# Kernel tuning notes

Hardware: AMD Instinct MI355X
Metric: run time of the kernel (lower is better)

## Reference

```python
import math
import jax
import jax.numpy as jnp
from jax import lax


D_MODEL = 1024
BATCH = 2
SEQ = 16384
DEPTH = 4

GRID_W = 64
CTX_LEN = 256
N_MIXERS = 3
D_FF = 4 * D_MODEL
NORM_EPS = 1e-6

DN_K_HEADS = 8
DN_V_HEADS = 16
DN_HEAD_K = 128
DN_HEAD_V = 128
DN_GROUP = DN_V_HEADS // DN_K_HEADS
DN_K_DIM = DN_K_HEADS * DN_HEAD_K
DN_V_DIM = DN_V_HEADS * DN_HEAD_V
DN_QKV_DIM = 2 * DN_K_DIM + DN_V_DIM
DN_IN_DIM = DN_QKV_DIM + DN_V_DIM + 4 * DN_V_HEADS
SHORT_CONV = 5
DN_CHUNK = 64

GLA_HEADS = 4
GLA_K_DIM = D_MODEL // 2
GLA_V_DIM = D_MODEL
GLA_HEAD_K = GLA_K_DIM // GLA_HEADS
GLA_HEAD_V = GLA_V_DIM // GLA_HEADS
GLA_GATE_RANK = 16
GLA_GATE_NORMALIZER = 16.0
GLA_IN_DIM = 2 * GLA_K_DIM + 2 * GLA_V_DIM + 2 * GLA_GATE_RANK
GLA_CHUNK = 64

ATTN_Q_HEADS = 8
ATTN_KV_HEADS = 2
ATTN_HEAD_DIM = 128
ATTN_GROUP = ATTN_Q_HEADS // ATTN_KV_HEADS
ATTN_Q_DIM = ATTN_Q_HEADS * ATTN_HEAD_DIM
ATTN_KV_DIM = ATTN_KV_HEADS * ATTN_HEAD_DIM
ATTN_IN_DIM = ATTN_Q_DIM + 2 * ATTN_KV_DIM
Q_BLOCK = 128
ROPE_THETA = 10000.0


F32 = jnp.float32


def rms_norm(x, g):
    xf = x.astype(F32)
    y = xf * lax.rsqrt(jnp.mean(xf * xf, axis=-1, keepdims=True) + NORM_EPS)
    return (y * g.astype(F32)).astype(x.dtype)


def l2_normalize(x):
    xf = x.astype(F32)
    return xf * lax.rsqrt(jnp.sum(xf * xf, axis=-1, keepdims=True) + NORM_EPS)


def modulate(h, shift, scale):
    return h * (1.0 + scale) + shift


def squared_relu_ffn(h, w1, w2):
    return jnp.square(jax.nn.relu(h @ w1)) @ w2


def short_conv(u, w):
    n = u.shape[1]
    pad = SHORT_CONV // 2
    up = jnp.pad(u, ((0, 0), (pad, pad), (0, 0)))
    out = up[:, 0:n] * w[:, 0]
    for tap in range(1, SHORT_CONV):
        out = out + up[:, tap:tap + n] * w[:, tap]
    return out


def to_chunks(t, chunk):
    b, h, n = t.shape[:3]
    t = t.reshape((b, h, n // chunk, chunk) + t.shape[3:])
    return jnp.moveaxis(t, 2, 0)


def from_chunks(t):
    t = jnp.moveaxis(t, 0, 2)
    b, h, nc, chunk = t.shape[:4]
    return t.reshape((b, h, nc * chunk) + t.shape[4:])


def time_flip(t):
    return jnp.flip(t, axis=2)


def identity(t):
    return t


def axial_rope_tables(n_rows):
    row = jnp.repeat(jnp.arange(n_rows), GRID_W).astype(F32)
    col = jnp.tile(jnp.arange(GRID_W), n_rows).astype(F32)
    axis_dim = ATTN_HEAD_DIM // 2
    inv_freq = jnp.power(ROPE_THETA, -jnp.arange(0, axis_dim, 2, dtype=F32) / axis_dim)
    ang_row = row[:, None] * inv_freq
    ang_col = col[:, None] * inv_freq
    return jnp.cos(ang_row), jnp.sin(ang_row), jnp.cos(ang_col), jnp.sin(ang_col)


def rotate_pairs(x, cos, sin):
    x1, x2 = jnp.split(x, 2, axis=-1)
    cs, sn = cos[:, None, :], sin[:, None, :]
    return jnp.concatenate([x1 * cs - x2 * sn, x1 * sn + x2 * cs], axis=-1)


def apply_axial_rope(x, tables):
    cos_r, sin_r, cos_c, sin_c = tables
    xf = x.astype(F32)
    half = ATTN_HEAD_DIM // 2
    y = jnp.concatenate([rotate_pairs(xf[..., :half], cos_r, sin_r),
                         rotate_pairs(xf[..., half:], cos_c, sin_c)], axis=-1)
    return y.astype(x.dtype)


def gated_delta_rule(q, k, v, g, beta, state):
    c = DN_CHUNK
    tri = jnp.tril(jnp.ones((c, c), dtype=bool))
    strict = jnp.tril(jnp.ones((c, c), dtype=bool), -1)
    eye = jnp.eye(c, dtype=F32)

    def step(s, xs):
        qc, kc, vc, gc, bc = xs
        qc = jnp.repeat(qc, DN_GROUP, axis=1)
        kc = jnp.repeat(kc, DN_GROUP, axis=1)
        gcum = jnp.cumsum(gc, axis=-1)
        decay = jnp.exp(jnp.where(tri, gcum[..., :, None] - gcum[..., None, :], -jnp.inf))
        kk = jnp.einsum('bhid,bhjd->bhij', kc, kc)
        m = jnp.where(strict, bc[..., :, None] * kk * decay, 0.0)
        rhs = jnp.concatenate([vc * bc[..., None], kc * (bc * jnp.exp(gcum))[..., None]], axis=-1)
        sol = lax.linalg.triangular_solve(eye + m, rhs, left_side=True, lower=True, unit_diagonal=True)
        u, w = sol[..., :DN_HEAD_V], sol[..., DN_HEAD_V:]
        v_new = u - jnp.einsum('bhid,bhdv->bhiv', w, s)
        a_qk = jnp.einsum('bhid,bhjd->bhij', qc, kc) * decay
        o = (jnp.einsum('bhid,bhdv->bhiv', qc * jnp.exp(gcum)[..., None], s)
             + jnp.einsum('bhij,bhjv->bhiv', a_qk, v_new))
        tail = jnp.exp(gcum[..., -1:] - gcum)
        s = (s * jnp.exp(gcum[..., -1])[..., None, None]
             + jnp.einsum('bhjd,bhjv->bhdv', kc * tail[..., None], v_new))
        return s, o

    xs = (to_chunks(q, c), to_chunks(k, c), to_chunks(v, c), to_chunks(g, c), to_chunks(beta, c))
    state, o = lax.scan(step, state, xs)
    return from_chunks(o), state


def gla_rule(q, k, v, gk, state):
    c = GLA_CHUNK
    tri = jnp.tril(jnp.ones((c, c), dtype=bool))[:, :, None]

    def step(s, xs):
        qc, kc, vc, gc = xs
        bcum = jnp.cumsum(gc, axis=-2)
        rel = jnp.exp(jnp.where(tri, bcum[..., :, None, :] - bcum[..., None, :, :], -jnp.inf))
        a_qk = jnp.einsum('bhid,bhjd,bhijd->bhij', qc, kc, rel)
        o = (jnp.einsum('bhij,bhjv->bhiv', a_qk, vc)
             + jnp.einsum('bhid,bhdv->bhiv', qc * jnp.exp(bcum), s))
        last = bcum[..., -1:, :]
        s = (s * jnp.exp(last[..., 0, :])[..., None]
             + jnp.einsum('bhjd,bhjv->bhdv', kc * jnp.exp(last - bcum), vc))
        return s, o

    xs = (to_chunks(q, c), to_chunks(k, c), to_chunks(v, c), to_chunks(gk, c))
    state, o = lax.scan(step, state, xs)
    return from_chunks(o), state


def deltanet_mixer(hx, hc, w_in, conv_w, a_log, dt_bias, norm_g, w_out, with_ctx_out):
    def project(h):
        bsz, n, _ = h.shape
        p = h @ w_in
        qkv = jax.nn.silu(short_conv(p[..., :DN_QKV_DIM], conv_w))
        z = p[..., DN_QKV_DIM:DN_QKV_DIM + DN_V_DIM]
        ab = p[..., DN_QKV_DIM + DN_V_DIM:].astype(F32)
        q = l2_normalize(qkv[..., :DN_K_DIM].reshape(bsz, n, DN_K_HEADS, DN_HEAD_K)) * DN_HEAD_K ** -0.5
        k = l2_normalize(qkv[..., DN_K_DIM:2 * DN_K_DIM].reshape(bsz, n, DN_K_HEADS, DN_HEAD_K))
        v = qkv[..., 2 * DN_K_DIM:].reshape(bsz, n, DN_V_HEADS, DN_HEAD_V).astype(F32)
        a = ab[..., :2 * DN_V_HEADS].reshape(bsz, n, 2, DN_V_HEADS)
        b = ab[..., 2 * DN_V_HEADS:].reshape(bsz, n, 2, DN_V_HEADS)
        g = -jnp.exp(a_log.astype(F32)) * jax.nn.softplus(a + dt_bias.astype(F32))
        beta = jax.nn.sigmoid(b)
        return (jnp.swapaxes(q, 1, 2), jnp.swapaxes(k, 1, 2), jnp.swapaxes(v, 1, 2),
                jnp.moveaxis(g, 1, -1), jnp.moveaxis(beta, 1, -1), z)

    qx, kx, vx, gx, bx, zx = project(hx)
    qc, kc, vc, gc, bc, zc = project(hc)
    bsz = hx.shape[0]
    out_x, out_c = [], []
    for d in range(2):
        flip = time_flip if d == 1 else identity
        state0 = jnp.zeros((bsz, DN_V_HEADS, DN_HEAD_K, DN_HEAD_V), F32)
        oc, state_c = gated_delta_rule(flip(qc), flip(kc), flip(vc), flip(gc[:, d]), flip(bc[:, d]), state0)
        ox, _ = gated_delta_rule(flip(qx), flip(kx), flip(vx), flip(gx[:, d]), flip(bx[:, d]), state_c)
        out_x.append(flip(ox))
        out_c.append(flip(oc))

    def readout(o, z):
        bsz_, n = z.shape[:2]
        o = rms_norm(jnp.swapaxes(o, 1, 2), norm_g)
        o = o * jax.nn.silu(z.reshape(bsz_, n, DN_V_HEADS, DN_HEAD_V).astype(F32))
        return o.reshape(bsz_, n, DN_V_DIM).astype(z.dtype) @ w_out

    yx = readout(out_x[0] + out_x[1], zx)
    yc = readout(out_c[0] + out_c[1], zc) if with_ctx_out else None
    return yx, yc


def gla_mixer(hx, hc, w_in, gate_w2, gate_b2, norm_g, w_out, with_ctx_out):
    def project(h):
        bsz, n, _ = h.shape
        p = h @ w_in
        q = p[..., :GLA_K_DIM].reshape(bsz, n, GLA_HEADS, GLA_HEAD_K).astype(F32) * GLA_HEAD_K ** -0.5
        k = p[..., GLA_K_DIM:2 * GLA_K_DIM].reshape(bsz, n, GLA_HEADS, GLA_HEAD_K).astype(F32)
        v = p[..., 2 * GLA_K_DIM:2 * GLA_K_DIM + GLA_V_DIM].reshape(bsz, n, GLA_HEADS, GLA_HEAD_V).astype(F32)
        gate = p[..., 2 * GLA_K_DIM + GLA_V_DIM:2 * GLA_K_DIM + 2 * GLA_V_DIM]
        low = p[..., 2 * GLA_K_DIM + 2 * GLA_V_DIM:].reshape(bsz, n, 2, GLA_GATE_RANK)
        logits = jnp.einsum('btdr,drk->btdk', low, gate_w2) + gate_b2
        gk = jax.nn.log_sigmoid(logits.astype(F32)) / GLA_GATE_NORMALIZER
        gk = gk.reshape(bsz, n, 2, GLA_HEADS, GLA_HEAD_K).transpose(0, 2, 3, 1, 4)
        return jnp.swapaxes(q, 1, 2), jnp.swapaxes(k, 1, 2), jnp.swapaxes(v, 1, 2), gk, gate

    qx, kx, vx, gx, zx = project(hx)
    qc, kc, vc, gc, zc = project(hc)
    bsz = hx.shape[0]
    out_x, out_c = [], []
    for d in range(2):
        flip = time_flip if d == 1 else identity
        state0 = jnp.zeros((bsz, GLA_HEADS, GLA_HEAD_K, GLA_HEAD_V), F32)
        oc, state_c = gla_rule(flip(qc), flip(kc), flip(vc), flip(gc[:, d]), state0)
        ox, _ = gla_rule(flip(qx), flip(kx), flip(vx), flip(gx[:, d]), state_c)
        out_x.append(flip(ox))
        out_c.append(flip(oc))

    def readout(o, z):
        bsz_, n = z.shape[:2]
        o = rms_norm(jnp.swapaxes(o, 1, 2), norm_g)
        o = o * jax.nn.silu(z.reshape(bsz_, n, GLA_HEADS, GLA_HEAD_V).astype(F32))
        return o.reshape(bsz_, n, GLA_V_DIM).astype(z.dtype) @ w_out

    yx = readout(out_x[0] + out_x[1], zx)
    yc = readout(out_c[0] + out_c[1], zc) if with_ctx_out else None
    return yx, yc


def attention_mixer(hx, hc, w_in, q_norm_g, k_norm_g, w_out, rope, with_ctx_out):
    def project(h):
        bsz, n, _ = h.shape
# ... rest of the reference not shown
```

## Files before the change

kernel.hip:

```cpp
#include <hip/hip_runtime.h>
#include <hip/hip_bf16.h>
#include <hip/hip_cooperative_groups.h>
#include <cstdio>
#include <cstdint>
namespace cg = cooperative_groups;
__device__ __forceinline__ int opaque_tid() { int t = threadIdx.x; asm volatile("" : "+v"(t)); return t; }
namespace pg8 {
#define PG8_LAS __attribute__((address_space(3)))
typedef unsigned short bf16_t;
typedef short bf16x8 __attribute__((ext_vector_type(8)));
typedef float f32x4 __attribute__((ext_vector_type(4)));
typedef unsigned u32x4 __attribute__((ext_vector_type(4)));
constexpr int BM = 256, BK = 64, HALF = 128, HTB = HALF * BK * 2  , STAGE_BYTES = 8 * HTB, NXCD = 8, WGM = 8;

__host__ __device__ __forceinline__ int lds_byte(int r, int c) { const int st = (r >> 4) * 2 + (c >> 5), rr = r & 15, cc = c & 31, ob = rr * 64 + cc * 2; return st * 1024 + (ob ^ (((ob >> 9) & 1) << 5)); }
__host__ __device__ __forceinline__ void stage_rc(int b, int& R, int& C) { const int st = b / 1024, sb = b % 1024, swz = sb ^ (((sb >> 9) & 1) << 5); R = (st >> 1) * 16 + swz / 64; C = (st & 1) * 32 + (swz % 64) / 2; }
__host__ __device__ __forceinline__ int perm32(int rho) { const int n = rho >> 4, i = rho & 15; return 8 * (i >> 2) + 4 * n + (i & 3); }

struct Unit { int pm, pn; };
struct Gemm { const bf16_t* A; const bf16_t* Bt; int M, N, K; };

struct StaticOrder {
    int nM, nN, nwg, G, c;
    __host__ __device__ void init(int M, int N, int G_, int c_) { nM = M / BM; nN = N / BM; nwg = nM * nN; G = G_; c = c_; }
// ... 313 lines not shown
  SWAIT(); SWRITE(1, SO); __syncthreads();
  for (int j = 1; j + 1 < NT; j += 2) {
    SBAR(); qkt(pB0, pB1, (bf16*)((char*)K_lds + SHM_K), qr, r32, hi);
    finishSM(pA0, pA1, alA, l_reg, pa0, pa1, pa2, pa3); SBAR();
    SLOAD(SO, (j + SDEPTH) * KVBLK); SBAR();
    pv_d0(o, vb0, pa0, pa1, pa2, pa3); partialSM(pB0, pB1, m_reg, mnB, alB);
    __syncthreads(); SWAIT(); SWRITE(0, SE);
    RESC(alB); __syncthreads();
    SBAR(); qkt(pA0, pA1, K_lds, qr, r32, hi);
    finishSM(pB0, pB1, alB, l_reg, pa0, pa1, pa2, pa3); SBAR();
    if (SDEPTH == 1 || j + 3 < NT) SLOAD(SE, (j + 1 + SDEPTH) * KVBLK); SBAR();
    pv_d0(o, vb0 + (int)SHM_V, pa0, pa1, pa2, pa3); partialSM(pA0, pA1, m_reg, mnA, alA);
    __syncthreads(); SWAIT(); SWRITE(1, SO);
    RESC(alA); __syncthreads();
  }
  SBAR(); qkt(pB0, pB1, (bf16*)((char*)K_lds + SHM_K), qr, r32, hi);
  finishSM(pA0, pA1, alA, l_reg, pa0, pa1, pa2, pa3); SBAR();
  pv_d0(o, vb0, pa0, pa1, pa2, pa3); partialSM(pB0, pB1, m_reg, mnB, alB);
  __syncthreads(); RESC(alB);
  finishSM(pB0, pB1, alB, l_reg, pa0, pa1, pa2, pa3); SBAR();
  pv_d0(o, vb0 + (int)SHM_V, pa0, pa1, pa2, pa3);
  if (hi == 0) li_l[r32] = l_reg; asm volatile("s_waitcnt lgkmcnt(0)" ::: "memory");
  float rli[16];
#pragma unroll
  for (int r = 0; r < 16; ++r) rli[r] = __builtin_amdgcn_rcpf(li_l[crow(r, hi)]);
  bf16* Ow = Ob + (long)(wid * QBLK) * LDO;
#pragma unroll
  for (int r = 0; r < 16; ++r) { int orow = crow(r, hi);
    for (int d0 = 0; d0 < 4; ++d0) Ow[(long)orow * LDO + d0 * 32 + r32] = __float2bfloat16(o[d0][r] * rli[r]); }
#undef SLOAD
#undef SWRITE
#undef SWAIT
#undef RESC
}

}
#define LAS __attribute__((address_space(3)))
typedef unsigned short bf16_t;
typedef short bf16x8 __attribute__((ext_vector_type(8)));
typedef short s16x4 __attribute__((ext_vector_type(4)));
typedef float f32x4 __attribute__((ext_vector_type(4)));
typedef float f32x16 __attribute__((ext_vector_type(16)));
typedef unsigned u32x4 __attribute__((ext_vector_type(4)));
typedef unsigned u32x2 __attribute__((ext_vector_type(2)));
using pg8::cvtpk_s; using pg8::bf_lo; using pg8::bf_hi; using pg8::silu_f;

constexpr int DM = 1024, SEQ = 16384, CTXL = 256, NLAT = 2 * SEQ, MROWS = NLAT + 2 * CTXL, DFF = 4096;
constexpr float EPS = 1e-6f;
constexpr size_t MiB = 1u << 20;
constexpr size_t WS_BAR = 512 * 1024, WS_BAR_BYTES = 16384;
constexpr size_t WS_MOD = 0, WS_CTX = 1 * MiB, WS_WT = 4 * MiB, WS_H = 41 * MiB, WS_AB = 106 * MiB, WS_RSTD = 115 * MiB, WS_P = 118 * MiB, WS_O = 378 * MiB, WS_END = 508 * MiB;
constexpr size_t WT_A = WS_WT, WT_Z = WS_WT + 9 * MiB, WT_O = WS_WT + 13 * MiB, WT_1 = WS_WT + 17 * MiB, WT_2 = WS_WT + 25 * MiB;
constexpr size_t WS_QM = 313 * MiB, WS_KM = 378 * MiB, WS_OGLA = 443 * MiB, WS_AQ = 41 * MiB, WS_EL = 74 * MiB;
constexpr size_t WS_TP = 4 * MiB, WS_HALO = 378 * MiB;
constexpr size_t WS_QR = 216 * MiB, WS_KR = 281 * MiB, WS_VR = 298 * MiB;
constexpr int SKV = SEQ + CTXL;
constexpr int LDS_BYTES = 155648;
enum { OP_MOD, OP_PREP, OP_GEMM_IN, OP_DNSCAN, OP_DNREDO, OP_GEMM_Z, OP_GEMM_OUT, OP_NORM2, OP_FFN1, OP_FFN2, OP_GLAPREP, OP_GLASCAN, OP_GLAGATE, OP_QKROPE, OP_ATTN, OP_DNHALO, OP_DNCONV, OP_DNT };

struct Args { const float* in[25]; float* out; unsigned char* ws; int ph_lo, ph_hi; };

__device__ __forceinline__ float wave_sum(float v) {
#pragma unroll
    for (int o = 1; o < 64; o <<= 1) v += __shfl_xor(v, o);
    return v;
}
__device__ __forceinline__ float softplus_f(float x) { return x > 20.f ? x : log1pf(__expf(x)); }
__device__ __forceinline__ float logsigmoid_f(float x) { return fminf(x, 0.f) - log1pf(__expf(-fabsf(x))); }
__device__ __forceinline__ bf16_t f2bf(float f) { return (bf16_t)(cvtpk_s(f, 0.f) & 0xffffu); }
__device__ __forceinline__ float bf2f(bf16_t v) { return __builtin_bit_cast(float, (unsigned)v << 16); }

__device__ __forceinline__ void transpose_item(const float* W, int ldw, int c0, int ncols, int K, bf16_t* WT, int row_off, LAS float* scr, int item, int lane) {
    const int nblk = ncols / 32, kb = item / nblk, nb = item % nblk, k0 = 64 * kb, n0 = 32 * nb;
    {
        const int kr = lane >> 3, n4 = 4 * (lane & 7); f32x4 v[8];
#pragma unroll
        for (int i = 0; i < 8; ++i) v[i] = *(const f32x4*)(W + (size_t)(k0 + kr + 8 * i) * ldw + c0 + n0 + n4);
#pragma unroll
        for (int i = 0; i < 8; ++i) { LAS float* d = scr + (kr + 8 * i) * 33 + n4; d[0] = v[i][0]; d[1] = v[i][1]; d[2] = v[i][2]; d[3] = v[i][3]; }
    }
    asm volatile("s_waitcnt lgkmcnt(0)" ::: "memory");
    const int c = lane & 7;
#pragma unroll
    for (int j = 0; j < 4; ++j) { const int n = (lane >> 3) + 8 * j; const LAS float* s = scr + (8 * c) * 33 + n;
        u32x4 o; o.x = cvtpk_s(s[0 * 33], s[1 * 33]); o.y = cvtpk_s(s[2 * 33], s[3 * 33]); o.z = cvtpk_s(s[4 * 33], s[5 * 33]); o.w = cvtpk_s(s[6 * 33], s[7 * 33]);
        *(u32x4*)(WT + (size_t)(row_off + n0 + n) * K + k0 + 8 * c) = o; }
    asm volatile("s_waitcnt lgkmcnt(0)" ::: "memory");
}
__device__ __forceinline__ void transpose_mat(const float* W, int ldw, int c0, int ncols, int K, bf16_t* WT, int row_off, LAS float* scr, int gw, int NGW, int lane) {
    const int nitems = (K / 64) * (ncols / 32);
    for (int it = gw; it < nitems; it += NGW) transpose_item(W, ldw, c0, ncols, K, WT, row_off, scr, it, lane);
}
__device__ __forceinline__ void normmod_rows(const float* xl, const float* xc, const float* g, const float* modl, int sidx, bf16_t* H, int gw, int NGW, int lane) {
    for (int row0 = gw; row0 < MROWS; row0 += 2 * NGW) {
        const int row1 = row0 + NGW; const bool has1 = row1 < MROWS; const int rows[2] = {row0, has1 ? row1 : row0};
        f32x4 v[2][4]; float ss[2] = {0.f, 0.f};
#pragma unroll
        for (int q = 0; q < 2; ++q) { const int row = rows[q]; const float* xr = row < NLAT ? xl + (size_t)row * DM : xc + (size_t)(row - NLAT) * DM;
#pragma unroll
            for (int j = 0; j < 4; ++j) v[q][j] = *(const f32x4*)(xr + 4 * lane + 256 * j); }
#pragma unroll
        for (int q = 0; q < 2; ++q)
#pragma unroll
            for (int j = 0; j < 4; ++j) ss[q] += (v[q][j][0] * v[q][j][0] + v[q][j][1] * v[q][j][1]) + (v[q][j][2] * v[q][j][2] + v[q][j][3] * v[q][j][3]);
#pragma unroll
        for (int q = 0; q < 2; ++q) {
            if (q == 1 && !has1) break;
            const int row = rows[q]; const int mi = row < SEQ ? 0 : (row < NLAT ? 1 : 2);
            const float* sh = modl + (size_t)mi * 6144 + (size_t)sidx * 1024; const float* sc = sh + 1024;
            const float rinv = rsqrtf(wave_sum(ss[q]) * (1.f / DM) + EPS);
#pragma unroll
// ... 625 lines not shown
#pragma unroll
                        for (int e = 0; e < 4; ++e) { const int x = 4 * g4 + e; KS[mt][x] = bv[e] * (bf2f(Vb[(i0 + e) * 128 + 32 * w + r]) - ev[e] * KS[mt][x]); } }
                bf16x8 Xp[4];
#pragma unroll
                for (int ks = 0; ks < 4; ++ks) Xp[ks] = pack_step(KS[ks >> 1], ks & 1);
                f32x16 VN[2];
#pragma unroll
                for (int mt = 0; mt < 2; ++mt) {
#pragma unroll
                    for (int x = 0; x < 16; ++x) VN[mt][x] = 0.f;
#pragma unroll
                    for (int ks = 0; ks < 4; ++ks) if (ks < 2 * mt + 2) VN[mt] = MFMA32(frag_perm(Tb, 72, 32 * mt + r, ks, h), Xp[ks], VN[mt]);
                }
                bf16x8 VNp[4];
#pragma unroll
                for (int ks = 0; ks < 4; ++ks) VNp[ks] = pack_step(VN[ks >> 1], ks & 1);
#pragma unroll
                for (int mt = 0; mt < 2; ++mt) {
#pragma unroll
                    for (int g4 = 0; g4 < 4; ++g4) { const f32x4 ev = *(const LAS f32x4*)(sc_eg + 32 * mt + 8 * g4 + 4 * h);
#pragma unroll
                        for (int e = 0; e < 4; ++e) QS[mt][4 * g4 + e] *= ev[e]; }
#pragma unroll
                    for (int ks = 0; ks < 4; ++ks) if (ks < 2 * mt + 2) QS[mt] = MFMA32(frag_perm(Ab, 72, 32 * mt + r, ks, h), VNp[ks], QS[mt]);
                }
#pragma unroll
                for (int mt = 0; mt < 2; ++mt)
#pragma unroll
                    for (int x = 0; x < 16; ++x) Vb[(32 * mt + crow(x, h)) * 128 + 32 * w + r] = f2bf(QS[mt][x]);
#pragma unroll
                for (int mt = 0; mt < 2; ++mt)
#pragma unroll
                    for (int g4 = 0; g4 < 4; ++g4) { const f32x4 tv = *(const LAS f32x4*)(sc_tail + 32 * mt + 8 * g4 + 4 * h);
#pragma unroll
                        for (int e = 0; e < 4; ++e) VN[mt][4 * g4 + e] *= tv[e]; }
#pragma unroll
                for (int ks = 0; ks < 4; ++ks) VNp[ks] = pack_step(VN[ks >> 1], ks & 1);
                const float dl = sc_dl[0];
#pragma unroll
                for (int kt = 0; kt < 4; ++kt)
#pragma unroll
                    for (int x = 0; x < 16; ++x) S[kt][x] *= dl;
#pragma unroll
                for (int ks = 0; ks < 4; ++ks) {
#pragma unroll
                    for (int kt = 0; kt < 4; ++kt) S[kt] = MFMA32(frag_tr(Kb, 136, 32 * kt, ks, lane), VNp[ks], S[kt]);
                }
                }
                BAR_LDS();
            }
        }
    }
}
__device__ __forceinline__ void gla_scan3(LAS unsigned char* lds, bf16_t* P  , const bf16_t* QM, const bf16_t* KM, const bf16_t* AQ, const float* EL, bf16_t* OB  ) {
    const int tid0 = opaque_tid(), wv = __builtin_amdgcn_readfirstlane(tid0 >> 6), role = wv >> 2, w = wv & 3;
    for (int unit = blockIdx.x; unit < 32; unit += gridDim.x) {
        const int b = unit >> 4, head = (unit >> 2) & 3, hf = (unit >> 1) & 1, dir = unit & 1;
        __syncthreads();
        if (role == 1) {
            GlPre pre;
            { int rb0; bool f0; dn_step_rb(0, dir, b, rb0, f0); gl_prefetch(pre, P, QM, KM, AQ, EL, rb0, dir, head, hf, opaque_tid() & 255); }
            for (int j = 0; j < 260; ++j) {
                const int t = opaque_tid() & 255;
                LAS unsigned char* base = lds + (j & 1) * GL_DIR;
                LAS bf16_t* Qm = (LAS bf16_t*)(base + GL_QM); LAS bf16_t* Km = (LAS bf16_t*)(base + GL_KM); LAS bf16_t* Vb = (LAS bf16_t*)(base + GL_VB); LAS bf16_t* Ab = (LAS bf16_t*)(base + GL_AB);
                LAS float* el = (LAS float*)(base + GL_EL);
                const int r0 = t >> 4, c8 = 8 * (t & 15);
#pragma unroll
                for (int v = 0; v < 4; ++v) { const int i = r0 + 16 * v, ip = dir ? 63 - i : i;
                    *(LAS u32x4*)(Qm + i * 136 + c8) = pre.q4[v]; *(LAS u32x4*)(Km + i * 136 + c8) = pre.k4[v]; *(LAS u32x4*)(Vb + ip * 136 + c8) = pre.v4[v]; }
                { const int c = t, row = c >> 3, cc = c & 7; *(LAS u32x4*)(Ab + row * 72 + 8 * cc) = pre.a0; }
                { const int c = 256 + t, row = c >> 3, cc = c & 7; *(LAS u32x4*)(Ab + row * 72 + 8 * cc) = pre.a1; }
                if (t < 128) el[t] = __expf(pre.elv);
                if (j + 1 < 260) { int rbn; bool fn; dn_step_rb(j + 1, dir, b, rbn, fn); gl_prefetch(pre, P, QM, KM, AQ, EL, rbn, dir, head, hf, t); }
                BAR_LDS();
            }
            BAR_LDS();
        } else {
            f32x16 S[4];
#pragma unroll
            for (int kt = 0; kt < 4; ++kt)
#pragma unroll
                for (int x = 0; x < 16; ++x) S[kt][x] = 0.f;
            BAR_LDS();
            for (int step = 0; step < 260; ++step) {
                const int lane = opaque_tid() & 63, r = lane & 31, h = lane >> 5;
                LAS unsigned char* base = lds + (step & 1) * GL_DIR;
                LAS bf16_t* Qm = (LAS bf16_t*)(base + GL_QM); LAS bf16_t* Km = (LAS bf16_t*)(base + GL_KM); LAS bf16_t* Vb = (LAS bf16_t*)(base + GL_VB); LAS bf16_t* Ab = (LAS bf16_t*)(base + GL_AB);
                LAS float* el = (LAS float*)(base + GL_EL);
                int rb; bool f_; dn_step_rb(step, dir, b, rb, f_);
#pragma unroll
                for (int kt = 0; kt < 4; ++kt)
#pragma unroll
                    for (int g4 = 0; g4 < 4; ++g4) { const f32x4 ev = *(const LAS f32x4*)(el + 32 * kt + 8 * g4 + 4 * h);
#pragma unroll
                        for (int e = 0; e < 4; ++e) S[kt][4 * g4 + e] *= ev[e]; }
                bf16x8 Vf[4];
#pragma unroll
                for (int ks = 0; ks < 4; ++ks) Vf[ks] = frag_tr(Vb, 136, 32 * w, ks, lane);
                f32x16 O[2];
#pragma unroll
                for (int mt = 0; mt < 2; ++mt) {
#pragma unroll
                    for (int x = 0; x < 16; ++x) O[mt][x] = 0.f;
#pragma unroll
                    for (int ks = 0; ks < 4; ++ks) if (ks < 2 * mt + 2) O[mt] = MFMA32(frag_perm(Ab, 72, 32 * mt + r, ks, h), Vf[ks], O[mt]);
                }
                __builtin_amdgcn_sched_barrier(0);
#pragma unroll
                for (int ks = 0; ks < 8; ++ks) {
                    const bf16x8 sp = pack_step(S[ks >> 1], ks & 1);
#pragma unroll
                    for (int mt = 0; mt < 2; ++mt) O[mt] = MFMA32(frag_perm(Qm, 136, 32 * mt + r, ks, h), sp, O[mt]);
                    if (ks & 1) __builtin_amdgcn_sched_barrier(0);
                }
#pragma unroll
                for (int mt = 0; mt < 2; ++mt)
#pragma unroll
                    for (int x = 0; x < 16; ++x) Vb[(32 * mt + crow(x, h)) * 136 + 32 * w + r] = f2bf(O[mt][x]);
                __builtin_amdgcn_sched_barrier(0);
#pragma unroll
                for (int ks = 0; ks < 4; ++ks) {
#pragma unroll
                    for (int kt = 0; kt < 4; ++kt) S[kt] = MFMA32(frag_tr(Km, 136, 32 * kt, ks, lane), Vf[ks], S[kt]);
                    __builtin_amdgcn_sched_barrier(0);
                }
                asm volatile("s_waitcnt lgkmcnt(0)" ::: "memory");
                {
                    const int rr_ = lane >> 2, c8_ = 8 * (lane & 3);
#pragma unroll
                    for (int v = 0; v < 4; ++v) { const int ip_ = rr_ + 16 * v, i_ = dir ? 63 - ip_ : ip_; const int oc_ = head * 256 + hf * 128 + 32 * w + c8_;
                        bf16_t* dst_ = dir ? P + (size_t)(rb * 64 + i_) * 3072 + oc_ : OB + (size_t)(rb * 64 + i_) * 1024 + oc_;
                        *(u32x4*)dst_ = *(const LAS u32x4*)(Vb + ip_ * 136 + 32 * w + c8_); }
                }
                BAR_LDS();
            }
        }
    }
}
#define XB_TMO      128
#define XB_XCNT(j)  (256  + 64 * (j))
#define XB_XSUB(j)  (1280 + 64 * (j))
#define XB_XGEN(j)  (2304 + 64 * (j))
#define XB_TOP      3328
#define XB_TOPGEN   3392
#define XCD_BAR_WORDS 3456
#define XB_SPIN_CAP (1u << 23)

__device__ __forceinline__ unsigned xb_ld(unsigned* p)              { return __hip_atomic_load(p, __ATOMIC_RELAXED, __HIP_MEMORY_SCOPE_AGENT); }
__device__ __forceinline__ unsigned xb_add(unsigned* p, unsigned v) { return __hip_atomic_fetch_add(p, v, __ATOMIC_RELAXED, __HIP_MEMORY_SCOPE_AGENT); }
__device__ __forceinline__ unsigned xb_xcc_id() { return (unsigned)__builtin_amdgcn_s_getreg((3 << 11) | 20) & 0xFu; }
#define XB_SPIN(cond, bar) do { unsigned _sp = 0; while (cond) { __builtin_amdgcn_s_sleep(1); \
    if ((++_sp & 255u) == 0u) { if (xb_ld(&(bar)[XB_TMO])) break; if (_sp > XB_SPIN_CAP) { atomicAdd(&(bar)[XB_TMO], 1u); break; } } } } while (0)

struct XcdBarrier {
    unsigned* bar; unsigned x;
    volatile LAS unsigned* st;
};

__device__ __forceinline__ XcdBarrier xcd_barrier_post(unsigned* bar, volatile LAS unsigned* st) {
    XcdBarrier b; b.bar = bar; b.x = xb_xcc_id(); b.st = st;
    if (threadIdx.x == 0) (void)xb_add(&bar[XB_XCNT(b.x)], 1u);
    return b;
}
__device__ __forceinline__ void xcd_barrier_complete(unsigned* bar, unsigned x, unsigned& nloc, unsigned& nx) {
    const unsigned G = gridDim.x * gridDim.y * gridDim.z;
    unsigned sum, cnt, mine, sp = 0u;
    for (;;) {
        sum = 0u; cnt = 0u; mine = 0u;
#pragma unroll
        for (unsigned j = 0; j < 16; ++j) { const unsigned c = xb_ld(&bar[XB_XCNT(j)]); sum += c; cnt += (c > 0u) ? 1u : 0u; mine = (j == x) ? c : mine; }
        if (sum == G) break;
        __builtin_amdgcn_s_sleep(1);
        if ((++sp & 255u) == 0u) { if (xb_ld(&bar[XB_TMO])) break; if (sp > XB_SPIN_CAP) { atomicAdd(&bar[XB_TMO], 1u); break; } }
    }
    nloc = mine > 0u ? mine : 1u; nx = cnt > 0u ? cnt : 1u;
}

__device__ __forceinline__ void xcd_barrier(const XcdBarrier& b) {
    asm volatile("s_waitcnt vmcnt(0)" ::: "memory");
    __syncthreads();
    if (threadIdx.x == 0) {
        unsigned* bar = b.bar;
        __builtin_amdgcn_s_waitcnt(0);
        unsigned nloc = b.st[0], nx = b.st[1];
        if (nloc == 0u) { xcd_barrier_complete(bar, b.x, nloc, nx); b.st[0] = nloc; b.st[1] = nx; }
        const unsigned old = xb_add(&bar[XB_XSUB(b.x)], 1u);
        const unsigned gen = old / nloc;
        if (old + 1u == (gen + 1u) * nloc) {
            __builtin_amdgcn_fence(__ATOMIC_RELEASE, "agent");
            asm volatile("s_waitcnt vmcnt(0)" ::: "memory");
            const unsigned og = xb_add(&bar[XB_TOP], 1u);
            const unsigned tg = og / nx;
            if (og + 1u == (tg + 1u) * nx) xb_add(&bar[XB_TOPGEN], 1u);
            else XB_SPIN(xb_ld(&bar[XB_TOPGEN]) == tg, bar);
            __builtin_amdgcn_fence(__ATOMIC_ACQUIRE, "agent");
            xb_add(&bar[XB_XGEN(b.x)], 1u);
            asm volatile("s_waitcnt vmcnt(0)" ::: "memory");
        } else {
            XB_SPIN(xb_ld(&bar[XB_XGEN(b.x)]) == gen, bar);
            __builtin_amdgcn_fence(__ATOMIC_ACQUIRE, "agent");
            asm volatile("s_waitcnt vmcnt(0)" ::: "memory");
        }
    }
    __syncthreads();
}

#define DUP_DN 0
#define DN_VARIANT 0
#define DN_VAR_PARITY0 0
#define DUP_GLA 0
#define DUP_ATT 0
#define DUP_GIN 0
#define DUP_FFN1 0
constexpr unsigned long long pack_ops(const int* ops, int n) { unsigned long long v = 0; for (int i = 0; i < n; ++i) v |= (unsigned long long)ops[i] << (5 * i); return v; }
struct OpList { unsigned long long code; int n; };
constexpr OpList make_list(int mix) {
    int ops[16] = {}; int n = 0;
    ops[n++] = OP_PREP; ops[n++] = OP_GEMM_IN; if (DUP_GIN && mix != 0) ops[n++] = OP_GEMM_IN;
    if (mix == 0) { ops[n++] = OP_DNCONV; ops[n++] = OP_DNT; ops[n++] = OP_DNSCAN; if (DUP_DN) ops[n++] = OP_DNSCAN; ops[n++] = OP_DNREDO; ops[n++] = OP_GEMM_Z; }
    else if (mix == 1) { ops[n++] = OP_GLAPREP; ops[n++] = OP_GLASCAN; ops[n++] = OP_GLAGATE; }
    else { ops[n++] = OP_QKROPE; ops[n++] = OP_ATTN; if (DUP_ATT) ops[n++] = OP_ATTN; }
    ops[n++] = OP_GEMM_OUT; ops[n++] = OP_NORM2; ops[n++] = OP_FFN1; if (DUP_FFN1 && mix != 0) ops[n++] = OP_FFN1; ops[n++] = OP_FFN2;
    return OpList{pack_ops(ops, n), n};
}
constexpr OpList L_DN = make_list(0), L_GL = make_list(1), L_AT = make_list(2);
constexpr int NPHASE = 1 + 2 * L_DN.n + L_GL.n + L_AT.n;
__device__ __forceinline__ void decode_phase(int ph, int& layer, int& op) {
    if (ph == 0) { layer = 0; op = OP_MOD; return; }
    int p = ph - 1;
    if (p < L_DN.n) { layer = 0; op = (int)((L_DN.code >> (5 * p)) & 31ull); return; } p -= L_DN.n;
    if (p < L_GL.n) { layer = 1; op = (int)((L_GL.code >> (5 * p)) & 31ull); return; } p -= L_GL.n;
    if (p < L_AT.n) { layer = 2; op = (int)((L_AT.code >> (5 * p)) & 31ull); return; } p -= L_AT.n;
    layer = 3; op = (int)((L_DN.code >> (5 * p)) & 31ull);
}

__global__ void __launch_bounds__(512, 2) mega(Args args) {
    extern __shared__ __attribute__((aligned(16))) unsigned char lds_raw[];
    LAS unsigned char* lds = (LAS unsigned char*)lds_raw;
    cg::grid_group grid = cg::this_grid();
    volatile LAS unsigned* xb_st = (volatile LAS unsigned*)(lds + LDS_BYTES - 64);
    if (threadIdx.x < 2) xb_st[threadIdx.x] = 0u;
    __syncthreads();
    const XcdBarrier xbar = xcd_barrier_post((unsigned*)(args.ws + WS_BAR), xb_st);
    const int G = gridDim.x, NGW = G * 8;
    unsigned char* ws = args.ws;
    const float* x_in = args.in[0]; const float* c_in = args.in[1]; const float* ctx_in = args.in[2]; const float* cctx_in = args.in[3];
    const float* ada_w = args.in[4]; const float* ada_b = args.in[5]; const float* norm_mix_g = args.in[6]; const float* norm_ffn_g = args.in[7];
    const float* ffn_w1 = args.in[8]; const float* ffn_w2 = args.in[9];
    float* MOD = (float*)(ws + WS_MOD); float* CTXC = (float*)(ws + WS_CTX); bf16_t* H = (bf16_t*)(ws + WS_H); float* ABF = (float*)(ws + WS_AB); float* RSTD = (float*)(ws + WS_RSTD);
    bf16_t* PB = (bf16_t*)(ws + WS_P); float* out = args.out;

    for (int ph = args.ph_lo; ph < args.ph_hi; ++ph) {
        int layer, op; decode_phase(ph, layer, op);
        const int mix = layer % 3, slot = layer / 3;
        const float* modl = MOD + (size_t)layer * 3 * 6144;
        const float* xl = layer == 0 ? x_in : out; const float* xc = layer == 0 ? ctx_in : CTXC;
        if (op == OP_MOD) {
            const int tid = opaque_tid(), lane = tid & 63, wave = __builtin_amdgcn_readfirstlane(tid >> 6); const int gw = blockIdx.x * 8 + wave; (void)lane; (void)gw; (void)tid;
            LAS float* sl = (LAS float*)lds; LAS float* red = sl + 3 * 1024;
            for (int e = tid; e < 3 * 1024; e += 512) { const float v = e < 2048 ? c_in[e] : cctx_in[e - 2048]; sl[e] = silu_f(v); }
            __syncthreads();
            for (int item = blockIdx.x; item < 4 * 96; item += G) {
                const int ly = item / 96, col = (item % 96) * 64 + lane;
                const float* wp = ada_w + ((size_t)ly * 1024 + 128 * wave) * 6144 + col;
                float a0 = 0.f, a1 = 0.f, a2 = 0.f;
#pragma unroll 8
                for (int k = 0; k < 128; ++k) { const float wv = wp[(size_t)k * 6144]; const int kk = 128 * wave + k; a0 += sl[kk] * wv; a1 += sl[1024 + kk] * wv; a2 += sl[2048 + kk] * wv; }
                red[(wave * 3 + 0) * 64 + lane] = a0; red[(wave * 3 + 1) * 64 + lane] = a1; red[(wave * 3 + 2) * 64 + lane] = a2;
                __syncthreads();
                if (tid < 192) { const int m = tid >> 6; float s = ada_b[(size_t)ly * 6144 + col];
#pragma unroll
                    for (int w2 = 0; w2 < 8; ++w2) s += red[(w2 * 3 + m) * 64 + lane];
                    MOD[((size_t)ly * 3 + m) * 6144 + col] = s; }
// ... 35 lines not shown
            normmod_rows(xl, xc, norm_mix_g + (size_t)layer * 1024, modl, 0, H, gw, NGW, lane);
            const bf16_t* OB = (const bf16_t*)(ws + WS_O);
            for (int row = gw; row < MROWS; row += NGW) {
                const u32x4* p = (const u32x4*)(OB + (size_t)row * 2048 + 32 * lane); float ss = 0.f;
#pragma unroll
                for (int v = 0; v < 4; ++v) { const u32x4 q = p[v]; const float a0 = bf_lo(q.x), a1 = bf_hi(q.x), a2 = bf_lo(q.y), a3 = bf_hi(q.y), a4 = bf_lo(q.z), a5 = bf_hi(q.z), a6 = bf_lo(q.w), a7 = bf_hi(q.w);
                    ss += (a0 * a0 + a1 * a1) + (a2 * a2 + a3 * a3) + (a4 * a4 + a5 * a5) + (a6 * a6 + a7 * a7); }
                ss += __shfl_xor(ss, 1); ss += __shfl_xor(ss, 2);
                if ((lane & 3) == 0) RSTD[(size_t)row * 16 + (lane >> 2)] = rsqrtf(ss * (1.f / 128.f) + EPS);
            }
        } else if (op == OP_DNHALO) {
            dn_halo_phase(PB, (bf16_t*)(ws + WS_HALO), G);
        } else if (op == OP_DNCONV) {
            dn_conv_phase(PB, (const bf16_t*)(ws + WS_HALO), args.in[11] + (size_t)slot * 4096 * 5, G);
        } else if (op == OP_DNT) {
            dn_t_phase(lds, PB, ABF, (bf16_t*)(ws + WS_TP), args.in[12] + (size_t)slot * 32, args.in[13] + (size_t)slot * 32, G);
            {
                unsigned z0 = 0u; asm volatile("" : "+v"(z0)); const u32x4 zv = (u32x4){z0, z0, z0, z0}; u32x4* zp = (u32x4*)(ws + WS_O);
                for (size_t e = (size_t)blockIdx.x * 512 + opaque_tid(); e < (size_t)MROWS * 2048 * 2 / 16; e += (size_t)G * 512) zp[e] = zv;
            }
        } else if (op == OP_NORM2) {
            const int tid = opaque_tid(), lane = tid & 63, wave = __builtin_amdgcn_readfirstlane(tid >> 6); const int gw = blockIdx.x * 8 + wave; (void)lane; (void)gw; (void)tid;
            normmod_rows(out, CTXC, norm_ffn_g + (size_t)layer * 1024, modl, 3, H, gw, NGW, lane);
        } else if (op == OP_GEMM_IN || op == OP_GEMM_Z || op == OP_GEMM_OUT || op == OP_FFN1 || op == OP_FFN2) {
            pg8::Gemm g; pg8::Epi E;
            E.mode = 0; E.O = PB; E.ldc = 4096; E.tail_pn = -1; E.halo = nullptr; E.F = ABF; E.ldf = 64; E.nf = 64; E.rstd = RSTD; E.ng = args.in[14] + (size_t)slot * 128;
            E.src_lat = xl; E.src_ctx = xc; E.dst_lat = out; E.dst_ctx = CTXC; E.mod = modl; E.gidx = 2;
            g.M = (layer == 3 && op != OP_GEMM_IN) ? NLAT : MROWS; g.A = H; g.K = 1024;
            bf16_t* OBUF = (bf16_t*)(ws + (mix == 1 ? WS_OGLA : WS_O));
            if (op == OP_GEMM_IN) {
                g.Bt = (const bf16_t*)(ws + WT_A);
                if (mix == 0) { g.N = 4352; E.ldc = 4096; E.tail_pn = 16; E.ldf = 64; E.nf = 64; E.halo = (bf16_t*)(ws + WS_HALO); }
                else if (mix == 1) { g.N = 3328; E.ldc = 3072; E.tail_pn = 12; E.ldf = 32; E.nf = 32; }
                else { g.N = 1536; E.ldc = 1536; }
            } else if (op == OP_GEMM_Z) {
                g.Bt = (const bf16_t*)(ws + WT_Z); g.N = 2048; E.mode = 2; E.O = OBUF; E.ldc = 2048;
            } else if (op == OP_GEMM_OUT) {
                g.A = OBUF; g.K = mix == 0 ? 2048 : 1024; g.Bt = (const bf16_t*)(ws + WT_O); g.N = 1024; E.mode = 3; E.gidx = 2;
            } else if (op == OP_FFN1) {
                g.Bt = (const bf16_t*)(ws + WT_1); g.N = 4096; E.mode = 1; E.ldc = 4096;
            } else {
                g.A = PB; g.K = 4096; g.Bt = (const bf16_t*)(ws + WT_2); g.N = 1024; E.mode = 3; E.gidx = 5; E.src_lat = out; E.src_ctx = CTXC;
            }
            pg8::StaticOrder S; S.init(g.M, g.N, G, (int)blockIdx.x);
#ifndef NO_GEMM
            pg8::gemm_phase<pg8::Epi, pg8::StaticOrder, true, true>(lds, g, S, E);
#endif
        } else if (op == OP_DNSCAN) {
#ifndef NO_DN
            if (DN_VARIANT && (ph & 1) == 0) dn_scan3<DN_VARIANT>(lds, PB, ABF, (const bf16_t*)(ws + WS_TP), (bf16_t*)(ws + WS_O)); else dn_scan3<0>(lds, PB, ABF, (const bf16_t*)(ws + WS_TP), (bf16_t*)(ws + WS_O));
#endif
        } else if (op == OP_GLAPREP) {
            gla_prep_phase(lds, PB, ABF, args.in[17], args.in[18], (bf16_t*)(ws + WS_QM), (bf16_t*)(ws + WS_KM), (bf16_t*)(ws + WS_AQ), (float*)(ws + WS_EL), G);
        } else if (op == OP_GLASCAN) {
#ifndef NO_GLA
            gla_scan3(lds, PB, (const bf16_t*)(ws + WS_QM), (const bf16_t*)(ws + WS_KM), (const bf16_t*)(ws + WS_AQ), (const float*)(ws + WS_EL), (bf16_t*)(ws + WS_OGLA));
#endif
        } else if (op == OP_GLAGATE) {
            const int tid = opaque_tid(), lane = tid & 63, wave = __builtin_amdgcn_readfirstlane(tid >> 6); const int gw = blockIdx.x * 8 + wave; (void)lane; (void)gw; (void)tid;
            bf16_t* OB = (bf16_t*)(ws + WS_OGLA); const float* ng = args.in[19];
            for (int row = gw; row < MROWS; row += NGW) {
                u32x4* p = (u32x4*)(OB + (size_t)row * 1024 + 16 * lane); const u32x4* gp = (const u32x4*)(PB + (size_t)row * 3072 + 2048 + 16 * lane); const u32x4* pb2 = (const u32x4*)(PB + (size_t)row * 3072 + 16 * lane);
                float o[16], z[16]; float ss = 0.f;
#pragma unroll
                for (int v = 0; v < 2; ++v) { const u32x4 q = p[v], gq = gp[v], q2 = pb2[v];
                    o[8 * v + 0] = bf_lo(q.x) + bf_lo(q2.x); o[8 * v + 1] = bf_hi(q.x) + bf_hi(q2.x); o[8 * v + 2] = bf_lo(q.y) + bf_lo(q2.y); o[8 * v + 3] = bf_hi(q.y) + bf_hi(q2.y); o[8 * v + 4] = bf_lo(q.z) + bf_lo(q2.z); o[8 * v + 5] = bf_hi(q.z) + bf_hi(q2.z); o[8 * v + 6] = bf_lo(q.w) + bf_lo(q2.w); o[8 * v + 7] = bf_hi(q.w) + bf_hi(q2.w);
                    z[8 * v + 0] = bf_lo(gq.x); z[8 * v + 1] = bf_hi(gq.x); z[8 * v + 2] = bf_lo(gq.y); z[8 * v + 3] = bf_hi(gq.y); z[8 * v + 4] = bf_lo(gq.z); z[8 * v + 5] = bf_hi(gq.z); z[8 * v + 6] = bf_lo(gq.w); z[8 * v + 7] = bf_hi(gq.w); }
#pragma unroll
                for (int e = 0; e < 16; ++e) ss += o[e] * o[e];
                ss += __shfl_xor(ss, 1); ss += __shfl_xor(ss, 2); ss += __shfl_xor(ss, 4); ss += __shfl_xor(ss, 8);
                const float rs = rsqrtf(ss * (1.f / 256.f) + EPS); const int cb = (16 * lane) & 255;
#pragma unroll
                for (int v = 0; v < 2; ++v) { float rr[8];
#pragma unroll
                    for (int e = 0; e < 8; ++e) rr[e] = o[8 * v + e] * rs * ng[cb + 8 * v + e] * silu_f(z[8 * v + e]);
                    u32x4 wv; wv.x = cvtpk_s(rr[0], rr[1]); wv.y = cvtpk_s(rr[2], rr[3]); wv.z = cvtpk_s(rr[4], rr[5]); wv.w = cvtpk_s(rr[6], rr[7]); p[v] = wv; }
            }
        } else if (op == OP_QKROPE) {
            const int tid = opaque_tid(), lane = tid & 63, wave = __builtin_amdgcn_readfirstlane(tid >> 6); const int gw = blockIdx.x * 8 + wave; (void)lane; (void)gw; (void)tid;
            bf16_t* QR = (bf16_t*)(ws + WS_QR); bf16_t* KR = (bf16_t*)(ws + WS_KR); bf16_t* VR = (bf16_t*)(ws + WS_VR);
            const float* qg = args.in[22]; const float* kg = args.in[23];
            const int hf = lane >> 5, j = lane & 31, e1 = 64 * hf + j, e2 = e1 + 32;
            const float inv_freq = exp2f(-(float)(2 * j) * (1.f / 64.f) * 13.287712379549449f);
            const float gq1 = qg[e1], gq2 = qg[e2], gk1 = kg[e1], gk2 = kg[e2];
            for (int rowa = gw; rowa < MROWS; rowa += 2 * NGW) {
                float x1[2][10], x2[2][10]; unsigned short va[2][4]; int rws[2]; rws[0] = rowa; rws[1] = rowa + NGW < MROWS ? rowa + NGW : rowa;
#pragma unroll
                for (int q = 0; q < 2; ++q) { const bf16_t* pr = PB + (size_t)rws[q] * 1536;
#pragma unroll
                    for (int hd = 0; hd < 10; ++hd) { x1[q][hd] = bf2f(pr[hd * 128 + e1]); x2[q][hd] = bf2f(pr[hd * 128 + e2]); }
                    va[q][0] = pr[1280 + e1]; va[q][1] = pr[1280 + e2]; va[q][2] = pr[1408 + e1]; va[q][3] = pr[1408 + e2]; }
#pragma unroll
                for (int q = 0; q < 2; ++q) {
                    if (q == 1 && rowa + NGW >= MROWS) break;
                    const int row = rws[q];
                    const bool lat = row < NLAT; const int b = lat ? row / SEQ : (row - NLAT) / CTXL; const int tpos = lat ? row % SEQ : (row - NLAT) % CTXL;
                    float cs = 1.f, sn = 0.f;
                    if (lat) { const float pos = (float)(hf == 0 ? tpos / 64 : tpos % 64); const float ang = pos * inv_freq; sn = sinf(ang); cs = cosf(ang); }
                    const int kpos = lat ? tpos : SEQ + tpos;
#pragma unroll
                    for (int hd = 0; hd < 10; ++hd) {
                        const float a1 = x1[q][hd], a2 = x2[q][hd];
                        const float rinv = rsqrtf(wave_sum(a1 * a1 + a2 * a2) * (1.f / 128.f) + EPS);
                        const float y1 = a1 * rinv * (hd < 8 ? gq1 : gk1), y2 = a2 * rinv * (hd < 8 ? gq2 : gk2);
                        const float o1 = y1 * cs - y2 * sn, o2 = y1 * sn + y2 * cs;
                        bf16_t* dst = hd < 8 ? QR + (size_t)row * 1024 + hd * 128 : KR + ((size_t)(b * 2 + (hd - 8)) * SKV + kpos) * 128;
                        dst[e1] = f2bf(o1); dst[e2] = f2bf(o2);
                    }
#pragma unroll
// ... 51 lines not shown
```

Measured before the change: 11.77 ms.

## Split GLA chunk scan into parallel segment-state pass plus combine pass

The GLA recurrent scan, previously run as 32 sequential units of 260 chunk steps each, is split into 8 segments per sequence. A new first pass computes each segment's end state and accumulated log-decay. The second pass starts each segment by combining all earlier segment states with their decays, then computes outputs. This exposes 8x more blocks for parallel work on a mostly idle GPU, at the cost of an extra state-only pass, extra global traffic for segment states, and an extra phase barrier. Some sched_barrier hints were also removed.

```diff
diff --git a/kernel.hip b/kernel.hip
--- a/kernel.hip
+++ b/kernel.hip
@@ -389,11 +389,12 @@
 constexpr size_t WS_MOD = 0, WS_CTX = 1 * MiB, WS_WT = 4 * MiB, WS_H = 41 * MiB, WS_AB = 106 * MiB, WS_RSTD = 115 * MiB, WS_P = 118 * MiB, WS_O = 378 * MiB, WS_END = 508 * MiB;
 constexpr size_t WT_A = WS_WT, WT_Z = WS_WT + 9 * MiB, WT_O = WS_WT + 13 * MiB, WT_1 = WS_WT + 17 * MiB, WT_2 = WS_WT + 25 * MiB;
 constexpr size_t WS_QM = 313 * MiB, WS_KM = 378 * MiB, WS_OGLA = 443 * MiB, WS_AQ = 41 * MiB, WS_EL = 74 * MiB;
+constexpr size_t WS_SEND = 77 * MiB, WS_DSUM = 93 * MiB;
 constexpr size_t WS_TP = 4 * MiB, WS_HALO = 378 * MiB;
 constexpr size_t WS_QR = 216 * MiB, WS_KR = 281 * MiB, WS_VR = 298 * MiB;
 constexpr int SKV = SEQ + CTXL;
 constexpr int LDS_BYTES = 155648;
-enum { OP_MOD, OP_PREP, OP_GEMM_IN, OP_DNSCAN, OP_DNREDO, OP_GEMM_Z, OP_GEMM_OUT, OP_NORM2, OP_FFN1, OP_FFN2, OP_GLAPREP, OP_GLASCAN, OP_GLAGATE, OP_QKROPE, OP_ATTN, OP_DNHALO, OP_DNCONV, OP_DNT };
+enum { OP_MOD, OP_PREP, OP_GEMM_IN, OP_DNSCAN, OP_DNREDO, OP_GEMM_Z, OP_GEMM_OUT, OP_NORM2, OP_FFN1, OP_FFN2, OP_GLAPREP, OP_GLASCAN, OP_GLAGATE, OP_QKROPE, OP_ATTN, OP_DNHALO, OP_DNCONV, OP_DNT, OP_GLASTATE };
 
 struct Args { const float* in[25]; float* out; unsigned char* ws; int ph_lo, ph_hi; };
 
@@ -1125,17 +1126,23 @@
         }
     }
 }
-__device__ __forceinline__ void gla_scan3(LAS unsigned char* lds, bf16_t* P  , const bf16_t* QM, const bf16_t* KM, const bf16_t* AQ, const float* EL, bf16_t* OB  ) {
+constexpr int GLA_NG = 8, GLA_SG = 33;
+template <int PASS>
+__device__ __forceinline__ void gla_scan3(LAS unsigned char* lds, bf16_t* P  , const bf16_t* QM, const bf16_t* KM, const bf16_t* AQ, const float* EL, bf16_t* OB  , float* SEND, float* DSUM) {
     const int tid0 = opaque_tid(), wv = __builtin_amdgcn_readfirstlane(tid0 >> 6), role = wv >> 2, w = wv & 3;
-    for (int unit = blockIdx.x; unit < 32; unit += gridDim.x) {
-        const int b = unit >> 4, head = (unit >> 2) & 3, hf = (unit >> 1) & 1, dir = unit & 1;
+    for (int unit = blockIdx.x; unit < 32 * GLA_NG; unit += gridDim.x) {
+        const int g = unit & (GLA_NG - 1), bu = unit >> 3;
+        const int b = bu >> 4, head = (bu >> 2) & 3, hf = (bu >> 1) & 1, dir = bu & 1;
+        if (PASS == 0 && g == GLA_NG - 1) continue;
+        const int lo = GLA_SG * g, hi = (lo + GLA_SG < 260) ? lo + GLA_SG : 260;
+        const int seq = (b * 4 + head) * 2 + dir;
         __syncthreads();
         if (role == 1) {
-            GlPre pre;
-            { int rb0; bool f0; dn_step_rb(0, dir, b, rb0, f0); gl_prefetch(pre, P, QM, KM, AQ, EL, rb0, dir, head, hf, opaque_tid() & 255); }
-            for (int j = 0; j < 260; ++j) {
+            GlPre pre; float dsum = 0.f;
+            { int rb0; bool f0; dn_step_rb(lo, dir, b, rb0, f0); gl_prefetch(pre, P, QM, KM, AQ, EL, rb0, dir, head, hf, opaque_tid() & 255); }
+            for (int j = lo; j < hi; ++j) {
                 const int t = opaque_tid() & 255;
-                LAS unsigned char* base = lds + (j & 1) * GL_DIR;
+                LAS unsigned char* base = lds + ((j - lo) & 1) * GL_DIR;
                 LAS bf16_t* Qm = (LAS bf16_t*)(base + GL_QM); LAS bf16_t* Km = (LAS bf16_t*)(base + GL_KM); LAS bf16_t* Vb = (LAS bf16_t*)(base + GL_VB); LAS bf16_t* Ab = (LAS bf16_t*)(base + GL_AB);
                 LAS float* el = (LAS float*)(base + GL_EL);
                 const int r0 = t >> 4, c8 = 8 * (t & 15);
@@ -1145,9 +1152,11 @@
                 { const int c = t, row = c >> 3, cc = c & 7; *(LAS u32x4*)(Ab + row * 72 + 8 * cc) = pre.a0; }
                 { const int c = 256 + t, row = c >> 3, cc = c & 7; *(LAS u32x4*)(Ab + row * 72 + 8 * cc) = pre.a1; }
                 if (t < 128) el[t] = __expf(pre.elv);
-                if (j + 1 < 260) { int rbn; bool fn; dn_step_rb(j + 1, dir, b, rbn, fn); gl_prefetch(pre, P, QM, KM, AQ, EL, rbn, dir, head, hf, t); }
+                dsum += pre.elv;
+                if (j + 1 < hi) { int rbn; bool fn; dn_step_rb(j + 1, dir, b, rbn, fn); gl_prefetch(pre, P, QM, KM, AQ, EL, rbn, dir, head, hf, t); }
                 BAR_LDS();
             }
+            if (PASS == 0 && hf == 0) { const int t = opaque_tid() & 255; if (t < 128) DSUM[(size_t)(seq * GLA_NG + g) * 128 + t] = dsum; }
             BAR_LDS();
         } else {
             f32x16 S[4];
@@ -1155,10 +1164,20 @@
             for (int kt = 0; kt < 4; ++kt)
 #pragma unroll
                 for (int x = 0; x < 16; ++x) S[kt][x] = 0.f;
+            if (PASS == 1) {
+                const int lane = opaque_tid() & 63, r = lane & 31, h = lane >> 5;
+                for (int gp = 0; gp < g; ++gp) {
+                    const float* se = SEND + (size_t)(seq * GLA_NG + gp) * 128 * 256 + hf * 128 + 32 * w + r; const float* ds = DSUM + (size_t)(seq * GLA_NG + gp) * 128;
+#pragma unroll
+                    for (int kt = 0; kt < 4; ++kt)
+#pragma unroll
+                        for (int x = 0; x < 16; ++x) { const int dk = 32 * kt + crow(x, h); S[kt][x] = __expf(ds[dk]) * S[kt][x] + se[(size_t)dk * 256]; }
+                }
+            }
             BAR_LDS();
-            for (int step = 0; step < 260; ++step) {
+            for (int step = lo; step < hi; ++step) {
                 const int lane = opaque_tid() & 63, r = lane & 31, h = lane >> 5;
-                LAS unsigned char* base = lds + (step & 1) * GL_DIR;
+                LAS unsigned char* base = lds + ((step - lo) & 1) * GL_DIR;
                 LAS bf16_t* Qm = (LAS bf16_t*)(base + GL_QM); LAS bf16_t* Km = (LAS bf16_t*)(base + GL_KM); LAS bf16_t* Vb = (LAS bf16_t*)(base + GL_VB); LAS bf16_t* Ab = (LAS bf16_t*)(base + GL_AB);
                 LAS float* el = (LAS float*)(base + GL_EL);
                 int rb; bool f_; dn_step_rb(step, dir, b, rb, f_);
@@ -1171,35 +1190,33 @@
                 bf16x8 Vf[4];
 #pragma unroll
                 for (int ks = 0; ks < 4; ++ks) Vf[ks] = frag_tr(Vb, 136, 32 * w, ks, lane);
-                f32x16 O[2];
-#pragma unroll
-                for (int mt = 0; mt < 2; ++mt) {
-#pragma unroll
-                    for (int x = 0; x < 16; ++x) O[mt][x] = 0.f;
-#pragma unroll
-                    for (int ks = 0; ks < 4; ++ks) if (ks < 2 * mt + 2) O[mt] = MFMA32(frag_perm(Ab, 72, 32 * mt + r, ks, h), Vf[ks], O[mt]);
-                }
-                __builtin_amdgcn_sched_barrier(0);
-#pragma unroll
-                for (int ks = 0; ks < 8; ++ks) {
-                    const bf16x8 sp = pack_step(S[ks >> 1], ks & 1);
-#pragma unroll
-                    for (int mt = 0; mt < 2; ++mt) O[mt] = MFMA32(frag_perm(Qm, 136, 32 * mt + r, ks, h), sp, O[mt]);
-                    if (ks & 1) __builtin_amdgcn_sched_barrier(0);
-                }
-#pragma unroll
-                for (int mt = 0; mt < 2; ++mt)
-#pragma unroll
-                    for (int x = 0; x < 16; ++x) Vb[(32 * mt + crow(x, h)) * 136 + 32 * w + r] = f2bf(O[mt][x]);
-                __builtin_amdgcn_sched_barrier(0);
+                if (PASS == 1) {
+                    f32x16 O[2];
+#pragma unroll
+                    for (int mt = 0; mt < 2; ++mt) {
+#pragma unroll
+                        for (int x = 0; x < 16; ++x) O[mt][x] = 0.f;
+#pragma unroll
+                        for (int ks = 0; ks < 4; ++ks) if (ks < 2 * mt + 2) O[mt] = MFMA32(frag_perm(Ab, 72, 32 * mt + r, ks, h), Vf[ks], O[mt]);
+                    }
+#pragma unroll
+                    for (int ks = 0; ks < 8; ++ks) {
+                        const bf16x8 sp = pack_step(S[ks >> 1], ks & 1);
+#pragma unroll
+                        for (int mt = 0; mt < 2; ++mt) O[mt] = MFMA32(frag_perm(Qm, 136, 32 * mt + r, ks, h), sp, O[mt]);
+                    }
+#pragma unroll
+                    for (int mt = 0; mt < 2; ++mt)
+#pragma unroll
+                        for (int x = 0; x < 16; ++x) Vb[(32 * mt + crow(x, h)) * 136 + 32 * w + r] = f2bf(O[mt][x]);
+                }
 #pragma unroll
                 for (int ks = 0; ks < 4; ++ks) {
 #pragma unroll
                     for (int kt = 0; kt < 4; ++kt) S[kt] = MFMA32(frag_tr(Km, 136, 32 * kt, ks, lane), Vf[ks], S[kt]);
-                    __builtin_amdgcn_sched_barrier(0);
-                }
-                asm volatile("s_waitcnt lgkmcnt(0)" ::: "memory");
-                {
+                }
+                if (PASS == 1) {
+                    asm volatile("s_waitcnt lgkmcnt(0)" ::: "memory");
                     const int rr_ = lane >> 2, c8_ = 8 * (lane & 3);
 #pragma unroll
                     for (int v = 0; v < 4; ++v) { const int ip_ = rr_ + 16 * v, i_ = dir ? 63 - ip_ : ip_; const int oc_ = head * 256 + hf * 128 + 32 * w + c8_;
@@ -1207,6 +1224,14 @@
                         *(u32x4*)dst_ = *(const LAS u32x4*)(Vb + ip_ * 136 + 32 * w + c8_); }
                 }
                 BAR_LDS();
+            }
+            if (PASS == 0) {
+                const int lane = opaque_tid() & 63, r = lane & 31, h = lane >> 5;
+                float* se = SEND + (size_t)(seq * GLA_NG + g) * 128 * 256 + hf * 128 + 32 * w + r;
+#pragma unroll
+                for (int kt = 0; kt < 4; ++kt)
+#pragma unroll
+                    for (int x = 0; x < 16; ++x) se[(size_t)(32 * kt + crow(x, h)) * 256] = S[kt][x];
             }
         }
     }
@@ -1292,7 +1317,7 @@
     int ops[16] = {}; int n = 0;
     ops[n++] = OP_PREP; ops[n++] = OP_GEMM_IN; if (DUP_GIN && mix != 0) ops[n++] = OP_GEMM_IN;
     if (mix == 0) { ops[n++] = OP_DNCONV; ops[n++] = OP_DNT; ops[n++] = OP_DNSCAN; if (DUP_DN) ops[n++] = OP_DNSCAN; ops[n++] = OP_DNREDO; ops[n++] = OP_GEMM_Z; }
-    else if (mix == 1) { ops[n++] = OP_GLAPREP; ops[n++] = OP_GLASCAN; ops[n++] = OP_GLAGATE; }
+    else if (mix == 1) { ops[n++] = OP_GLAPREP; ops[n++] = OP_GLASTATE; ops[n++] = OP_GLASCAN; ops[n++] = OP_GLAGATE; }
     else { ops[n++] = OP_QKROPE; ops[n++] = OP_ATTN; if (DUP_ATT) ops[n++] = OP_ATTN; }
     ops[n++] = OP_GEMM_OUT; ops[n++] = OP_NORM2; ops[n++] = OP_FFN1; if (DUP_FFN1 && mix != 0) ops[n++] = OP_FFN1; ops[n++] = OP_FFN2;
     return OpList{pack_ops(ops, n), n};
@@ -1434,9 +1459,11 @@
 #endif
         } else if (op == OP_GLAPREP) {
             gla_prep_phase(lds, PB, ABF, args.in[17], args.in[18], (bf16_t*)(ws + WS_QM), (bf16_t*)(ws + WS_KM), (bf16_t*)(ws + WS_AQ), (float*)(ws + WS_EL), G);
+        } else if (op == OP_GLASTATE) {
+            gla_scan3<0>(lds, PB, (const bf16_t*)(ws + WS_QM), (const bf16_t*)(ws + WS_KM), (const bf16_t*)(ws + WS_AQ), (const float*)(ws + WS_EL), (bf16_t*)(ws + WS_OGLA), (float*)(ws + WS_SEND), (float*)(ws + WS_DSUM));
         } else if (op == OP_GLASCAN) {
 #ifndef NO_GLA
-            gla_scan3(lds, PB, (const bf16_t*)(ws + WS_QM), (const bf16_t*)(ws + WS_KM), (const bf16_t*)(ws + WS_AQ), (const float*)(ws + WS_EL), (bf16_t*)(ws + WS_OGLA));
+            gla_scan3<1>(lds, PB, (const bf16_t*)(ws + WS_QM), (const bf16_t*)(ws + WS_KM), (const bf16_t*)(ws + WS_AQ), (const float*)(ws + WS_EL), (bf16_t*)(ws + WS_OGLA), (float*)(ws + WS_SEND), (float*)(ws + WS_DSUM));
 #endif
         } else if (op == OP_GLAGATE) {
             const int tid = opaque_tid(), lane = tid & 63, wave = __builtin_amdgcn_readfirstlane(tid >> 6); const int gw = blockIdx.x * 8 + wave; (void)lane; (void)gw; (void)tid;
```

Result: faster. 11.30 ms (-4.0%).
